# Kernel optimization log

Measured on AMD Instinct MI355X. Metric: run time of the kernel, lower is better.

## Reference

```python
"""Hybrid streaming encoder trunk, one inference step (DEPTH layers), two request groups sharing weights.

Each layer (macaron, Hymba-style parallel head groups):
  x += 0.5 * SwiGLU_a(RMSNorm(x))
  h  = RMSNorm(x); z = h @ w_in  (one combined projection, columns = [q | k | v | u])
       head group A: sliding-window GQA (window 128 rounded to whole chunks, chunk-causal) with
                     per-head attention sinks, QK-norm and partial rotary on first quarter of head dims
       head group B: multi-scale causal pooling mixer on u (windows 2/4/8/16 per channel group),
                     (mean - u) -> per-group linear map -> per-channel scale
  x += concat(A, B) @ w_out
  x += 0.5 * SwiGLU_b(RMSNorm(x))
  x += sigmoid(RMSNorm(x) @ w_pe_gate) * (p[i] @ w_pe_up)

Inputs:
  x_prompt (BATCH, SEQ, D_MODEL), x_sample (DEC_BATCH, DEC_SEQ, D_MODEL)
  p_prompt (DEPTH, BATCH, SEQ, 256), p_sample (DEPTH, DEC_BATCH, DEC_SEQ, 256)
  cache_k, cache_v (DEPTH, DEC_BATCH, min(WINDOW, PAST_LEN), N_KV_HEADS, HEAD_DIM): post-norm/rotary keys, values
  state_pool (DEPTH, DEC_BATCH, POOL_HIST, POOL_WIDTH): last 15 pooling-mixer input rows
  per-layer weights stacked on a leading DEPTH axis.
Output tuple:
  (y_prompt (BATCH, SEQ, D_MODEL), y_sample (DEC_BATCH, DEC_SEQ, D_MODEL),
   new_k_prompt (DEPTH, BATCH, WINDOW, N_KV_HEADS, HEAD_DIM), new_v_prompt (same),
   new_pool_prompt (DEPTH, BATCH, POOL_HIST, POOL_WIDTH),
   new_k_sample (DEPTH, DEC_BATCH, WINDOW, N_KV_HEADS, HEAD_DIM), new_v_sample (same),
   new_pool_sample (DEPTH, DEC_BATCH, POOL_HIST, POOL_WIDTH))
"""
import jax, jax.numpy as jnp
from jax import lax

D_MODEL = 1024
BATCH = 32
SEQ = 2048
DEPTH = 2
DEC_BATCH = 32
DEC_SEQ = 64
PAST_LEN = 4096

CHUNK = 64
PE_DIM = 256
HEAD_DIM = 64
ATTN_WIDTH = D_MODEL // 2
N_HEADS = ATTN_WIDTH // HEAD_DIM
N_KV_HEADS = max(1, N_HEADS // 4)
GQA_GROUP = N_HEADS // N_KV_HEADS
POOL_WIDTH = D_MODEL - ATTN_WIDTH
POOL_WINDOWS = (2, 4, 8, 16)
N_POOL_GROUPS = len(POOL_WINDOWS)
POOL_GROUP = POOL_WIDTH // N_POOL_GROUPS
POOL_HIST = max(POOL_WINDOWS) - 1
MIX_WIDTH = ATTN_WIDTH + POOL_WIDTH
WINDOW = 128
WIN_CHUNKS = WINDOW // CHUNK
ROPE_DIM = HEAD_DIM // 4
ROPE_THETA = 500000.0
D_FF = ((8 * D_MODEL // 3 + 255) // 256) * 256
EPS = 1e-6
NEG = -1e30
Q_COLS = N_HEADS * HEAD_DIM
KV_COLS = N_KV_HEADS * HEAD_DIM
IN_COLS = Q_COLS + 2 * KV_COLS + POOL_WIDTH


def rmsnorm(x, g):
    xf = x.astype(jnp.float32)
    y = xf * lax.rsqrt(jnp.mean(xf * xf, axis=-1, keepdims=True) + EPS)
    return (y * g.astype(jnp.float32)).astype(x.dtype)


def swiglu(h, w_in, w_out):
    gate, up = jnp.split(h @ w_in, 2, axis=-1)
    return (jax.nn.silu(gate) * up) @ w_out


def rope_partial(x, pos):
    half = ROPE_DIM // 2
    inv = jnp.power(jnp.float32(ROPE_THETA), -jnp.arange(half, dtype=jnp.float32) / half)
    ang = pos.astype(jnp.float32)[:, None] * inv[None, :]
    cos = jnp.cos(ang)[:, None, :]
    sin = jnp.sin(ang)[:, None, :]
    xf = x.astype(jnp.float32)
    x1, x2, rest = xf[..., :half], xf[..., half:ROPE_DIM], xf[..., ROPE_DIM:]
    out = jnp.concatenate([x1 * cos - x2 * sin, x2 * cos + x1 * sin, rest], axis=-1)
    return out.astype(x.dtype)


def mixer_inputs(h, w_in, q_norm, k_norm, pos):
    B, T, _ = h.shape
    z = h @ w_in
    q, k, v, u = jnp.split(z, [Q_COLS, Q_COLS + KV_COLS, Q_COLS + 2 * KV_COLS], axis=-1)
    q = rope_partial(rmsnorm(q.reshape(B, T, N_HEADS, HEAD_DIM), q_norm), pos)
    k = rope_partial(rmsnorm(k.reshape(B, T, N_KV_HEADS, HEAD_DIM), k_norm), pos)
    v = v.reshape(B, T, N_KV_HEADS, HEAD_DIM)
    return q, k, v, u


def attend(q, k, v, valid, sinks):
    B, N, Lq = q.shape[:3]
    qg = q.reshape(B, N, Lq, N_KV_HEADS, GQA_GROUP, HEAD_DIM)
    s = jnp.einsum('bnqhgd,bnshd->bnhgqs', qg, k).astype(jnp.float32) * (HEAD_DIM ** -0.5)
    s = jnp.where(valid[None, :, None, None, None, :], s, NEG)
    sink = jnp.broadcast_to(sinks.astype(jnp.float32).reshape(1, 1, N_KV_HEADS, GQA_GROUP, 1, 1),
                            s.shape[:-1] + (1,))
    pr = jax.nn.softmax(jnp.concatenate([s, sink], axis=-1), axis=-1)[..., :-1]
    o = jnp.einsum('bnhgqs,bnshd->bnqhgd', pr.astype(v.dtype), v)
    return o.reshape(B, N, Lq, ATTN_WIDTH)


def window_attn_prompt(q, k, v, sinks):
    B, T = q.shape[:2]
    NC = T // CHUNK
    pad = WIN_CHUNKS * CHUNK

    def band(x):
        xp = jnp.pad(x, ((0, 0), (pad, 0), (0, 0), (0, 0)))
        xc = xp.reshape(B, NC + WIN_CHUNKS, CHUNK, N_KV_HEADS, HEAD_DIM)
        return jnp.concatenate([xc[:, j:j + NC] for j in range(WIN_CHUNKS + 1)], axis=2)

    kb, vb = band(k), band(v)
    key_pos = (jnp.arange(NC)[:, None] * CHUNK - pad
               + jnp.arange((WIN_CHUNKS + 1) * CHUNK)[None, :])
    o = attend(q.reshape(B, NC, CHUNK, N_HEADS, HEAD_DIM), kb, vb, key_pos >= 0, sinks)
    return o.reshape(B, T, ATTN_WIDTH)


def window_attn_cached(q, k_all, v_all, sinks):
    B, T = q.shape[:2]
    Lk = k_all.shape[1]
    o = attend(q[:, None], k_all[:, None], v_all[:, None], jnp.ones((1, Lk), dtype=bool), sinks)
    return o.reshape(B, T, ATTN_WIDTH)


def pool_mix(u_ext, pos, w_pool, pool_scale):
    B = u_ext.shape[0]
    T = pos.shape[0]
    uf = u_ext.astype(jnp.float32)
    cs = jnp.concatenate([jnp.zeros_like(uf[:, :1]), lax.cumsum(uf, axis=1)], axis=1)
    end = cs[:, POOL_HIST + 1:]
    means = []
    for gi, w in enumerate(POOL_WINDOWS):
        sl = slice(gi * POOL_GROUP, (gi + 1) * POOL_GROUP)
        start = cs[:, POOL_HIST + 1 - w:POOL_HIST + 1 - w + T, sl]
        cnt = jnp.minimum(pos + 1, w).astype(jnp.float32)[:, None]
        means.append((end[..., sl] - start) / cnt)
    d = (jnp.concatenate(means, axis=-1) - uf[:, POOL_HIST:]).astype(u_ext.dtype)
    d = d.reshape(B, T, N_POOL_GROUPS, POOL_GROUP)
    y = jnp.einsum('btgc,gcd->btgd', d, w_pool).reshape(B, T, POOL_WIDTH)
    return y * pool_scale


def run_layer(x, pe, pos, k_hist, v_hist, u_hist, wts, i):
    x = x + 0.5 * swiglu(rmsnorm(x, wts['norm_ffa'][i]), wts['w_ffa_in'][i], wts['w_ffa_out'][i])
    h = rmsnorm(x, wts['norm_mix'][i])
    q, k, v, u = mixer_inputs(h, wts['w_in'][i], wts['q_norm'][i], wts['k_norm'][i], pos)
    if k_hist is None:
        a = window_attn_prompt(q, k, v, wts['sinks'][i])
        k_all, v_all = k, v
        u_ext = jnp.pad(u, ((0, 0), (POOL_HIST, 0), (0, 0)))
    else:
        k_all = jnp.concatenate([k_hist, k], axis=1)
        v_all = jnp.concatenate([v_hist, v], axis=1)
        a = window_attn_cached(q, k_all, v_all, wts['sinks'][i])
        u_ext = jnp.concatenate([u_hist, u], axis=1)
    m = pool_mix(u_ext, pos, wts['w_pool'][i], wts['pool_scale'][i])
    x = x + jnp.concatenate([a, m], axis=-1) @ wts['w_out'][i]
    x = x + 0.5 * swiglu(rmsnorm(x, wts['norm_ffb'][i]), wts['w_ffb_in'][i], wts['w_ffb_out'][i])
    gate = jax.nn.sigmoid(rmsnorm(x, wts['norm_pe'][i]) @ wts['w_pe_gate'][i])
    x = x + gate * (pe @ wts['w_pe_up'][i])
    return x, k_all[:, -WINDOW:], v_all[:, -WINDOW:], u_ext[:, -POOL_HIST:]


def setup_inputs(seed: int = 0) -> dict:
    key = jax.random.key(seed)
    ks = iter(jax.random.split(key, 32))

    def nrm(shape, scale):
        return jax.random.normal(next(ks), shape, jnp.float32) * scale

    win_rows = min(WINDOW, PAST_LEN)
    return {
        "x_prompt": nrm((BATCH, SEQ, D_MODEL), 1.0),
        "x_sample": nrm((DEC_BATCH, DEC_SEQ, D_MODEL), 1.0),
        "p_prompt": nrm((DEPTH, BATCH, SEQ, PE_DIM), 1.0),
        "p_sample": nrm((DEPTH, DEC_BATCH, DEC_SEQ, PE_DIM), 1.0),
        "cache_k": nrm((DEPTH, DEC_BATCH, win_rows, N_KV_HEADS, HEAD_DIM), 1.0),
        "cache_v": nrm((DEPTH, DEC_BATCH, win_rows, N_KV_HEADS, HEAD_DIM), 1.0),
        "state_pool": nrm((DEPTH, DEC_BATCH, POOL_HIST, POOL_WIDTH), 1.0),
        "norm_ffa": 1.0 + nrm((DEPTH, D_MODEL), 0.05),
        "w_ffa_in": nrm((DEPTH, D_MODEL, 2 * D_FF), D_MODEL ** -0.5),
        "w_ffa_out": nrm((DEPTH, D_FF, D_MODEL), D_FF ** -0.5),
        "norm_mix": 1.0 + nrm((DEPTH, D_MODEL), 0.05),
        "w_in": nrm((DEPTH, D_MODEL, IN_COLS), D_MODEL ** -0.5),
        "q_norm": 1.0 + nrm((DEPTH, HEAD_DIM), 0.05),
        "k_norm": 1.0 + nrm((DEPTH, HEAD_DIM), 0.05),
        "sinks": nrm((DEPTH, N_HEADS), 1.0),
        "w_pool": nrm((DEPTH, N_POOL_GROUPS, POOL_GROUP, POOL_GROUP), POOL_GROUP ** -0.5),
        "pool_scale": 1.0 + nrm((DEPTH, POOL_WIDTH), 0.05),
        "w_out": nrm((DEPTH, MIX_WIDTH, D_MODEL), MIX_WIDTH ** -0.5),
        "norm_ffb": 1.0 + nrm((DEPTH, D_MODEL), 0.05),
        "w_ffb_in": nrm((DEPTH, D_MODEL, 2 * D_FF), D_MODEL ** -0.5),
        "w_ffb_out": nrm((DEPTH, D_FF, D_MODEL), D_FF ** -0.5),
        "norm_pe": 1.0 + nrm((DEPTH, D_MODEL), 0.05),
        "w_pe_gate": nrm((DEPTH, D_MODEL, D_MODEL), D_MODEL ** -0.5),
        "w_pe_up": nrm((DEPTH, PE_DIM, D_MODEL), PE_DIM ** -0.5),
    }


def reference(x_prompt, x_sample, p_prompt, p_sample, cache_k, cache_v, state_pool,
              norm_ffa, w_ffa_in, w_ffa_out, norm_mix, w_in, q_norm, k_norm, sinks,
              w_pool, pool_scale, w_out, norm_ffb, w_ffb_in, w_ffb_out,
              norm_pe, w_pe_gate, w_pe_up):
    wts = dict(norm_ffa=norm_ffa, w_ffa_in=w_ffa_in, w_ffa_out=w_ffa_out,
               norm_mix=norm_mix, w_in=w_in, q_norm=q_norm, k_norm=k_norm, sinks=sinks,
               w_pool=w_pool, pool_scale=pool_scale, w_out=w_out,
               norm_ffb=norm_ffb, w_ffb_in=w_ffb_in, w_ffb_out=w_ffb_out,
               norm_pe=norm_pe, w_pe_gate=w_pe_gate, w_pe_up=w_pe_up)
    pos_p = jnp.arange(x_prompt.shape[1], dtype=jnp.int32)
    pos_s = PAST_LEN + jnp.arange(x_sample.shape[1], dtype=jnp.int32)
    xp, xs = x_prompt, x_sample
    kp, vp, up, ksm, vsm, usm = [], [], [], [], [], []
    for i in range(DEPTH):
        xp, k1, v1, u1 = run_layer(xp, p_prompt[i], pos_p, None, None, None, wts, i)
        xs, k2, v2, u2 = run_layer(xs, p_sample[i], pos_s, cache_k[i], cache_v[i], state_pool[i], wts, i)
        kp.append(k1); vp.append(v1); up.append(u1)
        ksm.append(k2); vsm.append(v2); usm.append(u2)
    return (xp, xs, jnp.stack(kp), jnp.stack(vp), jnp.stack(up),
            jnp.stack(ksm), jnp.stack(vsm), jnp.stack(usm))
```

## Files before the change

### kernel.hip

```cpp
#include <hip/hip_runtime.h>
#include <hip/hip_cooperative_groups.h>
#include <cstdio>
#include <cstdint>
namespace cg = cooperative_groups;
namespace pg8 {
#define PG8_LAS __attribute__((address_space(3)))
typedef unsigned short bf16_t;
typedef short bf16x8 __attribute__((ext_vector_type(8)));
typedef float f32x4 __attribute__((ext_vector_type(4)));
typedef unsigned u32x4 __attribute__((ext_vector_type(4)));
constexpr int BM = 256, BK = 64, HALF = 128, HTB = HALF * BK * 2  , STAGE_BYTES = 8 * HTB, NXCD = 8, WGM = 8;

__host__ __device__ __forceinline__ int lds_byte(int r, int c) { const int st = (r >> 4) * 2 + (c >> 5), rr = r & 15, cc = c & 31, ob = rr * 64 + cc * 2; return st * 1024 + (ob ^ (((ob >> 9) & 1) << 5)); }
__host__ __device__ __forceinline__ void stage_rc(int b, int& R, int& C) { const int st = b / 1024, sb = b % 1024, swz = sb ^ (((sb >> 9) & 1) << 5); R = (st >> 1) * 16 + swz / 64; C = (st & 1) * 32 + (swz % 64) / 2; }
__host__ __device__ __forceinline__ int perm32(int rho) { const int n = rho >> 4, i = rho & 15; return 8 * (i >> 2) + 4 * n + (i & 3); }

struct Unit { int pm, pn; };
struct Gemm { const bf16_t* A; const bf16_t* Bt; int M, N, K; };

struct StaticOrder {
    int nM, nN, nwg, G, c;
    __host__ __device__ void init(int M, int N, int G_, int c_) { nM = M / BM; nN = N / BM; nwg = nM * nN; G = G_; c = c_; }
    __host__ __device__ bool next(int i, Unit& u) const {
        const long L = (long)i * G + c; if (L >= nwg) return false;
// ... 128 lines not shown
}

#define LAS __attribute__((address_space(3)))
using pg8::f32x4; using pg8::u32x4; using pg8::bf16_t; using pg8::bf16x8; using pg8::Unit;
typedef float f32x2 __attribute__((ext_vector_type(2)));
typedef __bf16 bf16x2_t __attribute__((ext_vector_type(2)));
typedef unsigned u32x2 __attribute__((ext_vector_type(2)));
constexpr int DM = 1024, DFF = 2816, NFF2 = 5632, NIN = 1280, PED = 256;
constexpr int MP = 65536, MS = 2048, MT = MP + MS;
constexpr int NB = 32, SEQ = 2048, DSEQ = 64, NLAYER = 2;
constexpr float EPS = 1e-6f, LOG2E = 1.4426950408889634f;
constexpr size_t MiB = 1u << 20;
constexpr size_t WL_FFA_IN = 0, WL_FFA_OUT = 11 * MiB, WL_IN = WL_FFA_OUT + 5 * MiB + MiB / 2, WL_OUT = WL_IN + 2 * MiB + MiB / 2, WL_FFB_IN = WL_OUT + 2 * MiB,
                 WL_FFB_OUT = WL_FFB_IN + 11 * MiB, WL_PEG = WL_FFB_OUT + 5 * MiB + MiB / 2, WL_PEU = WL_PEG + 2 * MiB, WL_POOL = WL_PEU + MiB / 2, WL_STRIDE = 41 * MiB;
static_assert(WL_POOL + 131072 <= WL_STRIDE, "weights map");
constexpr size_t WS_W = 0, WS_XB = 82 * MiB, WS_ACT = 214 * MiB, WS_Z = WS_ACT, WS_MIX = WS_ACT + 165 * MiB, WS_U = WS_ACT, WS_PB = 577 * MiB, WS_SSQ = 643 * MiB, WS_ROPE = 646 * MiB, WS_XB2 = 647 * MiB, WS_END = 779 * MiB;
static_assert((size_t)MT * DM * 2 == 132 * MiB && (size_t)MT * DFF * 2 == 363 * MiB && (size_t)MT * NIN * 2 == 165 * MiB && (size_t)2 * MT * PED * 2 == 66 * MiB, "buffer sizes");
constexpr size_t O_Y = 0, O_KP = (size_t)MT * DM, O_VP = O_KP + 1048576, O_UP = O_VP + 1048576, O_KS = O_UP + 491520, O_VS = O_KS + 1048576, O_US = O_VS + 1048576, O_END = O_US + 491520;

struct Params {
    const float* in[24]; float* out; unsigned char* ws;
};
enum { I_XP = 0, I_XS, I_PP, I_PS, I_CK, I_CV, I_SP, I_NFFA, I_WFFA_IN, I_WFFA_OUT, I_NMIX, I_WIN, I_QN, I_KN, I_SINK, I_WPOOL, I_PSCALE, I_WOUT, I_NFFB, I_WFFB_IN, I_WFFB_OUT, I_NPE, I_WPEG, I_WPEU };

__device__ __forceinline__ unsigned pk2(float lo, float hi) { f32x2 v = {lo, hi}; bf16x2_t b = __builtin_convertvector(v, bf16x2_t); return __builtin_bit_cast(unsigned, b); }
__device__ __forceinline__ float bflo(unsigned w) { return __uint_as_float(w << 16); }
__device__ __forceinline__ float bfhi(unsigned w) { return __uint_as_float(w & 0xffff0000u); }
__device__ __forceinline__ float rstd_of(const float* ssq, int row) { return __builtin_amdgcn_rsqf(ssq[row] * (1.0f / 1024.0f) + EPS); }
__device__ __forceinline__ float silu_f(float g) { return g * __builtin_amdgcn_rcpf(1.0f + __builtin_amdgcn_exp2f(-LOG2E * g)); }
__device__ __forceinline__ float sigm_f(float g) { return __builtin_amdgcn_rcpf(1.0f + __builtin_amdgcn_exp2f(-LOG2E * g)); }
__device__ __forceinline__ float wave_sum(float v) {
// ... 142 lines not shown
    for (int t = gt; t < NLAYER * MT * 32; t += NGT) {
        const int o8 = t & 31, m = (t >> 5) % MT, l = (t >> 5) / MT;
        const float* src = ((m < MP) ? p.in[I_PP] + ((size_t)l * MP + m) * PED : p.in[I_PS] + ((size_t)l * MS + (m - MP)) * PED) + 8 * o8;
        const f32x4 a = *(const f32x4*)src, b = *(const f32x4*)(src + 4);
        u32x4 o; o.x = pk2(a[0], a[1]); o.y = pk2(a[2], a[3]); o.z = pk2(b[0], b[1]); o.w = pk2(b[2], b[3]);
        *(u32x4*)(pb + ((size_t)l * MT + m) * PED + 8 * o8) = o;
    }
    float* rope = (float*)(ws + WS_ROPE);
    for (int t = gt; t < 2112 * 8; t += NGT) {
        const int i = t & 7, idx = t >> 3, pos = idx < 2048 ? idx : 4096 + idx - 2048;
        const float ang = (float)pos * rope_inv(i); float c, s; sincos_d(ang, c, s);
        rope[idx * 16 + i] = c; rope[idx * 16 + 8 + i] = s;
    }
}

constexpr int KROW = 72, VROW = 200, DROW = 520;
constexpr int LK_OFF = 0, LV_OFF = 2 * 192 * KROW * 2, LMIX_END = LV_OFF + 2 * 64 * VROW * 2;
static_assert(LMIX_END <= 131072 && 64 * DROW * 2 <= 131072, "mixer LDS");
__device__ __forceinline__ bf16x8 pack8(const float* v) { u32x4 w; w.x = pk2(v[0], v[1]); w.y = pk2(v[2], v[3]); w.z = pk2(v[4], v[5]); w.w = pk2(v[6], v[7]); return __builtin_bit_cast(bf16x8, w); }
__device__ __forceinline__ void unpack8(u32x4 w, float* v) { v[0] = bflo(w.x); v[1] = bfhi(w.x); v[2] = bflo(w.y); v[3] = bfhi(w.y); v[4] = bflo(w.z); v[5] = bfhi(w.z); v[6] = bflo(w.w); v[7] = bfhi(w.w); }
__device__ __forceinline__ void loadu(const bf16_t* z, const float* sp, bool is_s, int c, int tok0, int c0, int t, float* u) {
    const int ps = c * 64 + t;
    if (t >= 0 || (!is_s && ps >= 0)) unpack8(*(const u32x4*)(z + (size_t)(tok0 + t) * NIN + 768 + c0), u);
    else if (is_s) { const f32x4 a = *(const f32x4*)(sp + (15 + t) * 512), bb = *(const f32x4*)(sp + (15 + t) * 512 + 4); u[0] = a[0]; u[1] = a[1]; u[2] = a[2]; u[3] = a[3]; u[4] = bb[0]; u[5] = bb[1]; u[6] = bb[2]; u[7] = bb[3]; }
    else {
#pragma unroll
        for (int i = 0; i < 8; ++i) u[i] = 0.f; }
}
__device__ __forceinline__ void mixer_unit(const Params& p, int layer, int cu, LAS unsigned char* L) {
    int tid_ = threadIdx.x; asm volatile("" : "+v"(tid_));
    const int tid = tid_, lane = tid & 63, wave = __builtin_amdgcn_readfirstlane(tid >> 6);
    const bool is_s = cu >= 1024;
    const int b = is_s ? cu - 1024 : (cu >> 5), c = is_s ? 0 : (cu & 31);
    const int tok0 = is_s ? MP + b * 64 : b * SEQ + c * 64;
    const int kstart = is_s ? 0 : (c >= 2 ? 0 : (2 - c) * 64);
    const int pidx0 = is_s ? 2048 : c * 64;
    const bf16_t* z = (const bf16_t*)(p.ws + WS_Z); bf16_t* mix = (bf16_t*)(p.ws + WS_MIX);
    const float* rope = (const float*)(p.ws + WS_ROPE);
    {
        const int sub = tid & 7;
        float kn[8];
#pragma unroll
        for (int i = 0; i < 8; ++i) kn[i] = p.in[I_KN][layer * 64 + sub * 8 + i];
#pragma unroll 1
        for (int pass = 0; pass < 6; ++pass) {
            const int kvh = pass / 3, seg = pass % 3, kk = seg * 64 + (tid >> 3);
            if (seg * 64 < kstart) continue;
            float v[8], vv[8];
            if (is_s && seg < 2) {
                const size_t o = ((((size_t)layer * NB + b) * 128 + kk) * 2 + kvh) * 64 + sub * 8;
                const f32x4 a0 = *(const f32x4*)(p.in[I_CK] + o), a1 = *(const f32x4*)(p.in[I_CK] + o + 4), c0 = *(const f32x4*)(p.in[I_CV] + o), c1 = *(const f32x4*)(p.in[I_CV] + o + 4);
#pragma unroll
                for (int i = 0; i < 4; ++i) { v[i] = a0[i]; v[4 + i] = a1[i]; vv[i] = c0[i]; vv[4 + i] = c1[i]; }
            } else {
                const size_t zr = (size_t)(tok0 + kk - 128) * NIN;
                unpack8(*(const u32x4*)(z + zr + 512 + kvh * 64 + sub * 8), v); unpack8(*(const u32x4*)(z + zr + 640 + kvh * 64 + sub * 8), vv);
                float ss = 0.f;
#pragma unroll
                for (int i = 0; i < 8; ++i) ss += v[i] * v[i];
                ss += __shfl_xor(ss, 1); ss += __shfl_xor(ss, 2); ss += __shfl_xor(ss, 4);
                const float rs = __builtin_amdgcn_rsqf(ss * (1.0f / 64.0f) + EPS);
                const float* rt = rope + (size_t)(pidx0 + kk - 128) * 16;
                const f32x4 c0 = *(const f32x4*)rt, c1 = *(const f32x4*)(rt + 4), s0 = *(const f32x4*)(rt + 8), s1 = *(const f32x4*)(rt + 12);
#pragma unroll
                for (int i = 0; i < 8; ++i) {
                    v[i] = v[i] * rs * kn[i];
                    const float pv = __shfl_xor(v[i], 1); const float cs = i < 4 ? c0[i & 3] : c1[i & 3], sn = i < 4 ? s0[i & 3] : s1[i & 3];
                    if (sub == 0) v[i] = v[i] * cs - pv * sn; else if (sub == 1) v[i] = v[i] * cs + pv * sn;
                }
            }
            *(LAS bf16x8*)(L + LK_OFF + ((kvh * 192 + kk) * KROW + sub * 8) * 2) = pack8(v);
#pragma unroll
            for (int i = 0; i < 8; i += 2) { const unsigned w = pk2(vv[i], vv[i + 1]);
                *(LAS unsigned short*)(L + LV_OFF + ((kvh * 64 + sub * 8 + i) * VROW + kk) * 2) = (unsigned short)(w & 0xffffu);
                *(LAS unsigned short*)(L + LV_OFF + ((kvh * 64 + sub * 8 + i + 1) * VROW + kk) * 2) = (unsigned short)(w >> 16); }
            int orow = -1;
            if (is_s) { if (kk >= 64) orow = kk - 64; } else if (c >= 30 && seg == 2) orow = (c - 30) * 64 + (kk - 128);
            if (orow >= 0) {
                const size_t o = ((((size_t)layer * NB + b) * 128 + orow) * 2 + kvh) * 64 + sub * 8;
                float* ok = p.out + (is_s ? O_KS : O_KP) + o; float* ov = p.out + (is_s ? O_VS : O_VP) + o;
                *(f32x4*)ok = (f32x4){v[0], v[1], v[2], v[3]}; *(f32x4*)(ok + 4) = (f32x4){v[4], v[5], v[6], v[7]};
                *(f32x4*)ov = (f32x4){vv[0], vv[1], vv[2], vv[3]}; *(f32x4*)(ov + 4) = (f32x4){vv[4], vv[5], vv[6], vv[7]};
            }
        }
    }
    __syncthreads();
    {
        const int h = wave, kvh = h >> 2, q16 = lane & 15, quad = lane >> 4;
        const float sinkv = p.in[I_SINK][layer * 8 + h] * LOG2E;
        float gq0[8], gq1[8];
#pragma unroll
        for (int i = 0; i < 8; ++i) { gq0[i] = p.in[I_QN][layer * 64 + 8 * quad + i]; gq1[i] = p.in[I_QN][layer * 64 + 32 + 8 * quad + i]; }
        const LAS unsigned char* Kb = L + LK_OFF + ((kvh * 192 + q16) * KROW + 8 * quad) * 2;
        const LAS unsigned char* Vb = L + LV_OFF + ((kvh * 64 + q16) * VROW + 4 * quad) * 2;
#pragma unroll 1
        for (int qb = 0; qb < 4; ++qb) {
            const int row = tok0 + 16 * qb + q16;
            float v0[8], v1[8];
            unpack8(*(const u32x4*)(z + (size_t)row * NIN + h * 64 + 8 * quad), v0); unpack8(*(const u32x4*)(z + (size_t)row * NIN + h * 64 + 32 + 8 * quad), v1);
            float ss = 0.f;
#pragma unroll
            for (int i = 0; i < 8; ++i) ss += v0[i] * v0[i] + v1[i] * v1[i];
            ss += __shfl_xor(ss, 16); ss += __shfl_xor(ss, 32);
            const float rs = __builtin_amdgcn_rsqf(ss * (1.0f / 64.0f) + EPS);
            const float* rt = rope + (size_t)(pidx0 + 16 * qb + q16) * 16;
            const f32x4 c0 = *(const f32x4*)rt, c1 = *(const f32x4*)(rt + 4), s0 = *(const f32x4*)(rt + 8), s1 = *(const f32x4*)(rt + 12);
            constexpr float QS = 0.125f * LOG2E;
#pragma unroll
            for (int i = 0; i < 8; ++i) {
                v0[i] = v0[i] * rs * gq0[i]; v1[i] = v1[i] * rs * gq1[i] * QS;
                const float pv = __shfl_xor(v0[i], 16); const float cs = i < 4 ? c0[i & 3] : c1[i & 3], sn = i < 4 ? s0[i & 3] : s1[i & 3];
                if (quad == 0) v0[i] = v0[i] * cs - pv * sn; else if (quad == 1) v0[i] = v0[i] * cs + pv * sn;
                v0[i] *= QS;
            }
            const bf16x8 qf0 = pack8(v0), qf1 = pack8(v1);
            f32x4 s[12];
#pragma unroll
            for (int kt = 0; kt < 12; ++kt) {
                if (16 * kt >= kstart) {
                    const bf16x8 k0 = *(const LAS bf16x8*)(Kb + kt * 16 * KROW * 2), k1 = *(const LAS bf16x8*)(Kb + kt * 16 * KROW * 2 + 64);
                    s[kt] = __builtin_amdgcn_mfma_f32_16x16x32_bf16(k0, qf0, (f32x4){0.f, 0.f, 0.f, 0.f}, 0, 0, 0);
                    s[kt] = __builtin_amdgcn_mfma_f32_16x16x32_bf16(k1, qf1, s[kt], 0, 0, 0);
                } else s[kt] = (f32x4){-1e30f, -1e30f, -1e30f, -1e30f};
            }
            float mx = sinkv;
#pragma unroll
            for (int kt = 0; kt < 12; ++kt) mx = fmaxf(fmaxf(mx, fmaxf(s[kt][0], s[kt][1])), fmaxf(s[kt][2], s[kt][3]));
            mx = fmaxf(mx, __shfl_xor(mx, 16)); mx = fmaxf(mx, __shfl_xor(mx, 32));
            float l = 0.f;
#pragma unroll
            for (int kt = 0; kt < 12; ++kt)
#pragma unroll
                for (int j = 0; j < 4; ++j) { s[kt][j] = __builtin_amdgcn_exp2f(s[kt][j] - mx); l += s[kt][j]; }
            l += __shfl_xor(l, 16); l += __shfl_xor(l, 32);
            l += __builtin_amdgcn_exp2f(sinkv - mx);
            f32x4 o[4];
#pragma unroll
            for (int dt = 0; dt < 4; ++dt) o[dt] = (f32x4){0.f, 0.f, 0.f, 0.f};
#pragma unroll
            for (int si = 0; si < 6; ++si) {
                if (32 * si >= kstart) {
                    u32x4 pw; pw.x = pk2(s[2 * si][0], s[2 * si][1]); pw.y = pk2(s[2 * si][2], s[2 * si][3]); pw.z = pk2(s[2 * si + 1][0], s[2 * si + 1][1]); pw.w = pk2(s[2 * si + 1][2], s[2 * si + 1][3]);
                    const bf16x8 pf = __builtin_bit_cast(bf16x8, pw);
#pragma unroll
                    for (int dt = 0; dt < 4; ++dt) {
                        const u32x2 a = *(const LAS u32x2*)(Vb + (dt * 16 * VROW + 32 * si) * 2), bq = *(const LAS u32x2*)(Vb + (dt * 16 * VROW + 32 * si + 16) * 2);
                        const u32x4 vw = {a.x, a.y, bq.x, bq.y};
                        o[dt] = __builtin_amdgcn_mfma_f32_16x16x32_bf16(__builtin_bit_cast(bf16x8, vw), pf, o[dt], 0, 0, 0);
                    }
                }
            }
            const float inv = 1.0f / l;
#pragma unroll
            for (int dt = 0; dt < 4; ++dt) { u32x2 w; w.x = pk2(o[dt][0] * inv, o[dt][1] * inv); w.y = pk2(o[dt][2] * inv, o[dt][3] * inv);
                *(u32x2*)(mix + (size_t)row * DM + h * 64 + 16 * dt + 4 * quad) = w; }
        }
    }
    __syncthreads();
    {
        const int oct = tid & 63, tg = tid >> 6, c0 = 8 * oct, g = oct >> 4, w = 2 << g, t0 = 8 * tg;
        const float* sp = p.in[I_SP] + ((size_t)layer * NB + b) * 15 * 512 + c0;
        float sum[8];
#pragma unroll
        for (int i = 0; i < 8; ++i) sum[i] = 0.f;
#pragma unroll 1
        for (int j = 1; j < 16; ++j) if (j < w) { float u[8]; loadu(z, sp, is_s, c, tok0, c0, t0 - j, u);
#pragma unroll
            for (int i = 0; i < 8; ++i) sum[i] += u[i]; }
#pragma unroll 1
        for (int ti = 0; ti < 8; ++ti) {
            const int t = t0 + ti; float u[8]; loadu(z, sp, is_s, c, tok0, c0, t, u);
            const int cnt = is_s ? w : min(c * 64 + t + 1, w); const float rc = 1.0f / (float)cnt;
            float d[8];
#pragma unroll
            for (int i = 0; i < 8; ++i) { sum[i] += u[i]; d[i] = sum[i] * rc - u[i]; }
            *(LAS bf16x8*)(L + (t * DROW + c0) * 2) = pack8(d);
            if (t >= 49 && (is_s || c == 31)) { float* o = p.out + (is_s ? O_US : O_UP) + (((size_t)layer * NB + b) * 15 + (t - 49)) * 512 + c0;
                *(f32x4*)o = (f32x4){u[0], u[1], u[2], u[3]}; *(f32x4*)(o + 4) = (f32x4){u[4], u[5], u[6], u[7]}; }
            float ul[8]; loadu(z, sp, is_s, c, tok0, c0, t - w + 1, ul);
#pragma unroll
            for (int i = 0; i < 8; ++i) sum[i] -= ul[i];
        }
    }
    __syncthreads();
    {
        const int g = wave >> 1, th = wave & 1, q16 = lane & 15, quad = lane >> 4;
        bf16x8 dfr[2][4];
#pragma unroll
        for (int tb = 0; tb < 2; ++tb)
#pragma unroll
            for (int ks = 0; ks < 4; ++ks) dfr[tb][ks] = *(const LAS bf16x8*)(L + ((32 * th + 16 * tb + q16) * DROW + 128 * g + 32 * ks + 8 * quad) * 2);
        const bf16_t* wp = (const bf16_t*)(p.ws + WS_W + (size_t)layer * WL_STRIDE + WL_POOL) + (size_t)g * 128 * 128;
#pragma unroll 2
        for (int nt = 0; nt < 8; ++nt) {
            bf16x8 wf[4];
#pragma unroll
            for (int ks = 0; ks < 4; ++ks) wf[ks] = *(const bf16x8*)(wp + (16 * nt + q16) * 128 + 32 * ks + 8 * quad);
#pragma unroll
            for (int tb = 0; tb < 2; ++tb) {
                f32x4 o = (f32x4){0.f, 0.f, 0.f, 0.f};
#pragma unroll
// ... 17 lines not shown
    prologue(p, L);
    grid.sync();
#pragma unroll 1
    for (int layer = 0; layer < NLAYER; ++layer) {
        { PHASE_VARS pg8::Gemm g{ly == 0 ? xb : (const bf16_t*)(ws + WS_XB2), (const bf16_t*)(wl + WL_FFA_IN), MT, NFF2, DM}; pg8::StaticOrder S; S.init(MT, NFF2, G, c); EpiSwiglu E{act, sq};
          pg8::gemm_phase<EpiSwiglu, pg8::StaticOrder, true, true>(L, g, S, E); }
        grid.sync();
        { PHASE_VARS pg8::Gemm g{act, (const bf16_t*)(wl + WL_FFA_OUT), MT, DM, DFF}; pg8::StaticOrder S; S.init(MT, DM, G, c);
          EpiResid<0> E{ly == 0 ? xb : (const bf16_t*)(ws + WS_XB2), xb, nullptr, sq + MT, 0.5f, nullptr, nullptr};
          pg8::gemm_phase<EpiResid<0>, pg8::StaticOrder, true, true>(L, g, S, E); }
        grid.sync();
        { PHASE_VARS pg8::Gemm g{xb, (const bf16_t*)(wl + WL_IN), MT, NIN, DM}; pg8::StaticOrder S; S.init(MT, NIN, G, c); EpiStore E{zb, NIN, sq + MT};
          pg8::gemm_phase<EpiStore, pg8::StaticOrder, true, true>(L, g, S, E); }
        grid.sync();
#pragma unroll 1
        for (int cu = c; cu < 1056; cu += G) mixer_unit(p, layer, cu, L);
        grid.sync();
        { PHASE_VARS pg8::Gemm g{mixb, (const bf16_t*)(wl + WL_OUT), MT, DM, DM}; pg8::StaticOrder S; S.init(MT, DM, G, c);
          EpiResid<0> E{xb, xb, nullptr, sq + 2 * MT, 1.0f, nullptr, nullptr};
          pg8::gemm_phase<EpiResid<0>, pg8::StaticOrder, true, true>(L, g, S, E); }
        grid.sync();
        { PHASE_VARS pg8::Gemm g{xb, (const bf16_t*)(wl + WL_FFB_IN), MT, NFF2, DM}; pg8::StaticOrder S; S.init(MT, NFF2, G, c); EpiSwiglu E{act, sq + 2 * MT};
          pg8::gemm_phase<EpiSwiglu, pg8::StaticOrder, true, true>(L, g, S, E); }
        grid.sync();
        { PHASE_VARS pg8::Gemm g{act, (const bf16_t*)(wl + WL_FFB_OUT), MT, DM, DFF}; pg8::StaticOrder S; S.init(MT, DM, G, c);
          EpiResid<0> E{xb, xb, nullptr, sq + 3 * MT, 0.5f, nullptr, nullptr};
          pg8::gemm_phase<EpiResid<0>, pg8::StaticOrder, true, true>(L, g, S, E); }
        grid.sync();
        { PHASE_VARS pg8::Gemm g{(const bf16_t*)(ws + WS_PB) + (size_t)ly * MT * PED, (const bf16_t*)(wl + WL_PEU), MT, DM, PED}; pg8::StaticOrder S; S.init(MT, DM, G, c); EpiStore E{ub, DM, nullptr};
          pg8::gemm_phase<EpiStore, pg8::StaticOrder, true, true>(L, g, S, E); }
        { PHASE_VARS pg8::Gemm g{xb, (const bf16_t*)(wl + WL_PEG), MT, DM, DM}; pg8::StaticOrder S; S.init(MT, DM, G, c);
          EpiResid<1> E{xb, (bf16_t*)(ws + WS_XB2), ly + 1 < NLAYER ? nullptr : xres, sq + 4 * MT, 1.0f, ub, sq + 3 * MT};
          pg8::gemm_phase<EpiResid<1>, pg8::StaticOrder, true, true>(L, g, S, E); }
        if (layer + 1 < NLAYER) grid.sync();
    }
}

extern "C" void kernel_launch(void* const* d_in, const int* in_sizes, int n_in, void* d_out, int out_size, void* d_ws, size_t ws_size, hipStream_t stream) {
    static int grid = 0;
    if (grid == 0) {
        if (n_in != 24 || in_sizes[0] != MP * DM || (size_t)out_size != O_END || ws_size < WS_END) { fprintf(stderr, "kernel_launch: unexpected shapes (n_in %d, in0 %d, out %d, ws %zu)\n", n_in, n_in > 0 ? in_sizes[0] : -1, out_size, ws_size); grid = -1; return; }
        int dev = 0, cus = 0, per_cu = 0;
        if (hipGetDevice(&dev) != hipSuccess || hipDeviceGetAttribute(&cus, hipDeviceAttributeMultiprocessorCount, dev) != hipSuccess) { grid = -1; return; }
        if (hipFuncSetAttribute((const void*)hymba_fwd, hipFuncAttributeMaxDynamicSharedMemorySize, LDS_BYTES) != hipSuccess) { fprintf(stderr, "kernel_launch: hipFuncSetAttribute failed\n"); grid = -1; return; }
        if (hipOccupancyMaxActiveBlocksPerMultiprocessor(&per_cu, (const void*)hymba_fwd, 512, LDS_BYTES) != hipSuccess || per_cu < 1) { fprintf(stderr, "kernel_launch: occupancy query says %d\n", per_cu); per_cu = 1; }
        (void)hipGetLastError();
        grid = cus * 1;
// ... 10 lines not shown
```

Measured before the change: 6.843 ms.

## Restructure mixer unit loads, use transpose LDS reads, overlap PE-up GEMM

```diff
diff --git a/kernel.hip b/kernel.hip
--- a/kernel.hip
+++ b/kernel.hip
@@ -166,7 +166,7 @@
 constexpr size_t WL_FFA_IN = 0, WL_FFA_OUT = 11 * MiB, WL_IN = WL_FFA_OUT + 5 * MiB + MiB / 2, WL_OUT = WL_IN + 2 * MiB + MiB / 2, WL_FFB_IN = WL_OUT + 2 * MiB,
                  WL_FFB_OUT = WL_FFB_IN + 11 * MiB, WL_PEG = WL_FFB_OUT + 5 * MiB + MiB / 2, WL_PEU = WL_PEG + 2 * MiB, WL_POOL = WL_PEU + MiB / 2, WL_STRIDE = 41 * MiB;
 static_assert(WL_POOL + 131072 <= WL_STRIDE, "weights map");
-constexpr size_t WS_W = 0, WS_XB = 82 * MiB, WS_ACT = 214 * MiB, WS_Z = WS_ACT, WS_MIX = WS_ACT + 165 * MiB, WS_U = WS_ACT, WS_PB = 577 * MiB, WS_SSQ = 643 * MiB, WS_ROPE = 646 * MiB, WS_XB2 = 647 * MiB, WS_END = 779 * MiB;
+constexpr size_t WS_W = 0, WS_XB = 82 * MiB, WS_ACT = 214 * MiB, WS_Z = WS_ACT, WS_MIX = WS_ACT + 165 * MiB, WS_U = WS_ACT, WS_PB = 577 * MiB, WS_SSQ = 643 * MiB, WS_ROPE = 646 * MiB, WS_XB2 = 647 * MiB, WS_U2 = 779 * MiB, WS_END = 911 * MiB;
 static_assert((size_t)MT * DM * 2 == 132 * MiB && (size_t)MT * DFF * 2 == 363 * MiB && (size_t)MT * NIN * 2 == 165 * MiB && (size_t)2 * MT * PED * 2 == 66 * MiB, "buffer sizes");
 constexpr size_t O_Y = 0, O_KP = (size_t)MT * DM, O_VP = O_KP + 1048576, O_UP = O_VP + 1048576, O_KS = O_UP + 491520, O_VS = O_KS + 1048576, O_US = O_VS + 1048576, O_END = O_US + 491520;
 
@@ -339,19 +339,45 @@
     }
 }
 
-constexpr int KROW = 72, VROW = 200, DROW = 520;
-constexpr int LK_OFF = 0, LV_OFF = 2 * 192 * KROW * 2, LMIX_END = LV_OFF + 2 * 64 * VROW * 2;
+constexpr int KROW = 72, DROW = 520;
+constexpr int LK_OFF = 0, LV_OFF = 2 * 192 * KROW * 2, LMIX_END = 2 * LV_OFF;
 static_assert(LMIX_END <= 131072 && 64 * DROW * 2 <= 131072, "mixer LDS");
+typedef short v4i16_t __attribute__((ext_vector_type(4)));
+__device__ __forceinline__ u32x2 tr_read(const LAS unsigned char* q) { const v4i16_t r = __builtin_amdgcn_ds_read_tr16_b64_v4i16((LAS v4i16_t*)q); return __builtin_bit_cast(u32x2, r); }
 __device__ __forceinline__ bf16x8 pack8(const float* v) { u32x4 w; w.x = pk2(v[0], v[1]); w.y = pk2(v[2], v[3]); w.z = pk2(v[4], v[5]); w.w = pk2(v[6], v[7]); return __builtin_bit_cast(bf16x8, w); }
 __device__ __forceinline__ void unpack8(u32x4 w, float* v) { v[0] = bflo(w.x); v[1] = bfhi(w.x); v[2] = bflo(w.y); v[3] = bfhi(w.y); v[4] = bflo(w.z); v[5] = bfhi(w.z); v[6] = bflo(w.w); v[7] = bfhi(w.w); }
-__device__ __forceinline__ void loadu(const bf16_t* z, const float* sp, bool is_s, int c, int tok0, int c0, int t, float* u) {
-    const int ps = c * 64 + t;
-    if (t >= 0 || (!is_s && ps >= 0)) unpack8(*(const u32x4*)(z + (size_t)(tok0 + t) * NIN + 768 + c0), u);
-    else if (is_s) { const f32x4 a = *(const f32x4*)(sp + (15 + t) * 512), bb = *(const f32x4*)(sp + (15 + t) * 512 + 4); u[0] = a[0]; u[1] = a[1]; u[2] = a[2]; u[3] = a[3]; u[4] = bb[0]; u[5] = bb[1]; u[6] = bb[2]; u[7] = bb[3]; }
-    else {
-#pragma unroll
-        for (int i = 0; i < 8; ++i) u[i] = 0.f; }
-}
+
+template <int W> __device__ __forceinline__ void pool_stage(const Params& p, const bf16_t* z, int layer, bool is_s, int b, int c, int tok0, int g, int half, int lane, LAS unsigned char* L) {
+    const int oct = lane & 15, tq = lane >> 4, c0 = 128 * g + 8 * oct, t0 = 32 * half + 8 * tq;
+    const float* sp = p.in[I_SP] + ((size_t)layer * NB + b) * 15 * 512 + c0;
+    u32x4 raw[W + 7];
+#pragma unroll
+    for (int j = 0; j < W + 7; ++j) {
+        const int t = t0 - (W - 1) + j;
+        u32x4 r = {0u, 0u, 0u, 0u};
+        if (t >= 0 || (!is_s && c * 64 + t >= 0)) r = *(const u32x4*)(z + (size_t)(tok0 + t) * NIN + 768 + c0);
+        else if (is_s) { const f32x4 a = *(const f32x4*)(sp + (15 + t) * 512), bb = *(const f32x4*)(sp + (15 + t) * 512 + 4); r.x = pk2(a[0], a[1]); r.y = pk2(a[2], a[3]); r.z = pk2(bb[0], bb[1]); r.w = pk2(bb[2], bb[3]); }
+        raw[j] = r;
+    }
+    float sum[8];
+#pragma unroll
+    for (int i = 0; i < 8; ++i) sum[i] = 0.f;
+#pragma unroll
+    for (int j = 0; j < W - 1; ++j) { float u[8]; unpack8(raw[j], u);
+#pragma unroll
+        for (int i = 0; i < 8; ++i) sum[i] += u[i]; }
+#pragma unroll
+    for (int ti = 0; ti < 8; ++ti) {
+        const int t = t0 + ti; float u[8], ul[8], d[8]; unpack8(raw[W - 1 + ti], u); unpack8(raw[ti], ul);
+        const int cnt = is_s ? W : min(c * 64 + t + 1, W); const float rc = 1.0f / (float)cnt;
+#pragma unroll
+        for (int i = 0; i < 8; ++i) { sum[i] += u[i]; d[i] = sum[i] * rc - u[i]; sum[i] -= ul[i]; }
+        *(LAS bf16x8*)(L + (t * DROW + c0) * 2) = pack8(d);
+        if (t >= 49 && (is_s || c == 31)) { float* o = p.out + (is_s ? O_US : O_UP) + (((size_t)layer * NB + b) * 15 + (t - 49)) * 512 + c0;
+            *(f32x4*)o = (f32x4){u[0], u[1], u[2], u[3]}; *(f32x4*)(o + 4) = (f32x4){u[4], u[5], u[6], u[7]}; }
+    }
+}
+
 __device__ __forceinline__ void mixer_unit(const Params& p, int layer, int cu, LAS unsigned char* L) {
     int tid_ = threadIdx.x; asm volatile("" : "+v"(tid_));
     const int tid = tid_, lane = tid & 63, wave = __builtin_amdgcn_readfirstlane(tid >> 6);
@@ -362,154 +388,155 @@
     const int pidx0 = is_s ? 2048 : c * 64;
     const bf16_t* z = (const bf16_t*)(p.ws + WS_Z); bf16_t* mix = (bf16_t*)(p.ws + WS_MIX);
     const float* rope = (const float*)(p.ws + WS_ROPE);
+    const int q16 = lane & 15, quad = lane >> 4, h = wave, kvhq = h >> 2;
+    const int piece = tid & 31, rsub = tid >> 5, sub = piece & 7, kvh = (piece >> 3) & 1; const bool isK = piece < 16;
+    const int klo = is_s ? 128 : kstart, npass = (192 - klo) >> 4;
+    u32x4 raw[12], qraw[4][2];
+#pragma unroll
+    for (int ps = 0; ps < 12; ++ps) if (ps < npass) raw[ps] = *(const u32x4*)(z + (size_t)(tok0 + klo + 16 * ps + rsub - 128) * NIN + 512 + piece * 8);
+    if (is_s) {
+#pragma unroll 1
+        for (int ps = 0; ps < 8; ++ps) {
+            const int kk = 16 * ps + rsub; const size_t o = ((((size_t)layer * NB + b) * 128 + kk) * 2 + kvh) * 64 + sub * 8;
+            const float* src = (isK ? p.in[I_CK] : p.in[I_CV]) + o;
+            const f32x4 a0 = *(const f32x4*)src, a1 = *(const f32x4*)(src + 4);
+            float v[8] = {a0[0], a0[1], a0[2], a0[3], a1[0], a1[1], a1[2], a1[3]};
+            *(LAS bf16x8*)(L + (isK ? LK_OFF : LV_OFF) + ((kvh * 192 + kk) * KROW + sub * 8) * 2) = pack8(v);
+            if (kk >= 64) { float* dst = p.out + (isK ? O_KS : O_VS) + ((((size_t)layer * NB + b) * 128 + (kk - 64)) * 2 + kvh) * 64 + sub * 8; *(f32x4*)dst = a0; *(f32x4*)(dst + 4) = a1; }
+        }
+    }
     {
-        const int sub = tid & 7;
         float kn[8];
 #pragma unroll
         for (int i = 0; i < 8; ++i) kn[i] = p.in[I_KN][layer * 64 + sub * 8 + i];
-#pragma unroll 1
-        for (int pass = 0; pass < 6; ++pass) {
-            const int kvh = pass / 3, seg = pass % 3, kk = seg * 64 + (tid >> 3);
-            if (seg * 64 < kstart) continue;
-            float v[8], vv[8];
-            if (is_s && seg < 2) {
-                const size_t o = ((((size_t)layer * NB + b) * 128 + kk) * 2 + kvh) * 64 + sub * 8;
-                const f32x4 a0 = *(const f32x4*)(p.in[I_CK] + o), a1 = *(const f32x4*)(p.in[I_CK] + o + 4), c0 = *(const f32x4*)(p.in[I_CV] + o), c1 = *(const f32x4*)(p.in[I_CV] + o + 4);
-#pragma unroll
-                for (int i = 0; i < 4; ++i) { v[i] = a0[i]; v[4 + i] = a1[i]; vv[i] = c0[i]; vv[4 + i] = c1[i]; }
-            } else {
-                const size_t zr = (size_t)(tok0 + kk - 128) * NIN;
-                unpack8(*(const u32x4*)(z + zr + 512 + kvh * 64 + sub * 8), v); unpack8(*(const u32x4*)(z + zr + 640 + kvh * 64 + sub * 8), vv);
-                float ss = 0.f;
-#pragma unroll
-                for (int i = 0; i < 8; ++i) ss += v[i] * v[i];
-                ss += __shfl_xor(ss, 1); ss += __shfl_xor(ss, 2); ss += __shfl_xor(ss, 4);
-                const float rs = __builtin_amdgcn_rsqf(ss * (1.0f / 64.0f) + EPS);
+#pragma unroll
+        for (int ps = 0; ps < 12; ++ps) if (ps < npass) {
+            const int kk = klo + 16 * ps + rsub;
+            float v[8]; unpack8(raw[ps], v);
+            float ss = 0.f;
+#pragma unroll
+            for (int i = 0; i < 8; ++i) ss += v[i] * v[i];
+            ss += __shfl_xor(ss, 1); ss += __shfl_xor(ss, 2); ss += __shfl_xor(ss, 4);
+            const float rs = __builtin_amdgcn_rsqf(ss * (1.0f / 64.0f) + EPS);
+            float pv[8];
+#pragma unroll
+            for (int i = 0; i < 8; ++i) { if (isK) v[i] = v[i] * rs * kn[i]; pv[i] = __shfl_xor(v[i], 1); }
+            if (isK && sub < 2) {
                 const float* rt = rope + (size_t)(pidx0 + kk - 128) * 16;
                 const f32x4 c0 = *(const f32x4*)rt, c1 = *(const f32x4*)(rt + 4), s0 = *(const f32x4*)(rt + 8), s1 = *(const f32x4*)(rt + 12);
 #pragma unroll
-                for (int i = 0; i < 8; ++i) {
-                    v[i] = v[i] * rs * kn[i];
-                    const float pv = __shfl_xor(v[i], 1); const float cs = i < 4 ? c0[i & 3] : c1[i & 3], sn = i < 4 ? s0[i & 3] : s1[i & 3];
-                    if (sub == 0) v[i] = v[i] * cs - pv * sn; else if (sub == 1) v[i] = v[i] * cs + pv * sn;
-                }
-            }
-            *(LAS bf16x8*)(L + LK_OFF + ((kvh * 192 + kk) * KROW + sub * 8) * 2) = pack8(v);
-#pragma unroll
-            for (int i = 0; i < 8; i += 2) { const unsigned w = pk2(vv[i], vv[i + 1]);
-                *(LAS unsigned short*)(L + LV_OFF + ((kvh * 64 + sub * 8 + i) * VROW + kk) * 2) = (unsigned short)(w & 0xffffu);
-                *(LAS unsigned short*)(L + LV_OFF + ((kvh * 64 + sub * 8 + i + 1) * VROW + kk) * 2) = (unsigned short)(w >> 16); }
+                for (int i = 0; i < 8; ++i) { const float cs = i < 4 ? c0[i & 3] : c1[i & 3], sn = i < 4 ? s0[i & 3] : s1[i & 3]; v[i] = (sub == 0) ? v[i] * cs - pv[i] * sn : v[i] * cs + pv[i] * sn; }
+            }
+            *(LAS bf16x8*)(L + (isK ? LK_OFF : LV_OFF) + ((kvh * 192 + kk) * KROW + sub * 8) * 2) = pack8(v);
             int orow = -1;
-            if (is_s) { if (kk >= 64) orow = kk - 64; } else if (c >= 30 && seg == 2) orow = (c - 30) * 64 + (kk - 128);
+            if (is_s) orow = kk - 64; else if (c >= 30 && kk >= 128) orow = (c - 30) * 64 + (kk - 128);
             if (orow >= 0) {
-                const size_t o = ((((size_t)layer * NB + b) * 128 + orow) * 2 + kvh) * 64 + sub * 8;
-                float* ok = p.out + (is_s ? O_KS : O_KP) + o; float* ov = p.out + (is_s ? O_VS : O_VP) + o;
-                *(f32x4*)ok = (f32x4){v[0], v[1], v[2], v[3]}; *(f32x4*)(ok + 4) = (f32x4){v[4], v[5], v[6], v[7]};
-                *(f32x4*)ov = (f32x4){vv[0], vv[1], vv[2], vv[3]}; *(f32x4*)(ov + 4) = (f32x4){vv[4], vv[5], vv[6], vv[7]};
+                float* dst = p.out + (isK ? (is_s ? O_KS : O_KP) : (is_s ? O_VS : O_VP)) + ((((size_t)layer * NB + b) * 128 + orow) * 2 + kvh) * 64 + sub * 8;
+                *(f32x4*)dst = (f32x4){v[0], v[1], v[2], v[3]}; *(f32x4*)(dst + 4) = (f32x4){v[4], v[5], v[6], v[7]};
             }
         }
     }
-    __syncthreads();
+#pragma unroll
+    for (int qb = 0; qb < 4; ++qb) { const bf16_t* qp = z + (size_t)(tok0 + 16 * qb + q16) * NIN + h * 64 + 8 * quad; qraw[qb][0] = *(const u32x4*)qp; qraw[qb][1] = *(const u32x4*)(qp + 32); }
+    bf16x8 qf[4][2];
     {
-        const int h = wave, kvh = h >> 2, q16 = lane & 15, quad = lane >> 4;
-        const float sinkv = p.in[I_SINK][layer * 8 + h] * LOG2E;
         float gq0[8], gq1[8];
 #pragma unroll
         for (int i = 0; i < 8; ++i) { gq0[i] = p.in[I_QN][layer * 64 + 8 * quad + i]; gq1[i] = p.in[I_QN][layer * 64 + 32 + 8 * quad + i]; }
-        const LAS unsigned char* Kb = L + LK_OFF + ((kvh * 192 + q16) * KROW + 8 * quad) * 2;
-        const LAS unsigned char* Vb = L + LV_OFF + ((kvh * 64 + q16) * VROW + 4 * quad) * 2;
-#pragma unroll 1
+        constexpr float QS = 0.125f * LOG2E;
+#pragma unroll
         for (int qb = 0; qb < 4; ++qb) {
-            const int row = tok0 + 16 * qb + q16;
-            float v0[8], v1[8];
-            unpack8(*(const u32x4*)(z + (size_t)row * NIN + h * 64 + 8 * quad), v0); unpack8(*(const u32x4*)(z + (size_t)row * NIN + h * 64 + 32 + 8 * quad), v1);
+            float v0[8], v1[8]; unpack8(qraw[qb][0], v0); unpack8(qraw[qb][1], v1);
             float ss = 0.f;
 #pragma unroll
             for (int i = 0; i < 8; ++i) ss += v0[i] * v0[i] + v1[i] * v1[i];
             ss += __shfl_xor(ss, 16); ss += __shfl_xor(ss, 32);
             const float rs = __builtin_amdgcn_rsqf(ss * (1.0f / 64.0f) + EPS);
-            const float* rt = rope + (size_t)(pidx0 + 16 * qb + q16) * 16;
-            const f32x4 c0 = *(const f32x4*)rt, c1 = *(const f32x4*)(rt + 4), s0 = *(const f32x4*)(rt + 8), s1 = *(const f32x4*)(rt + 12);
-            constexpr float QS = 0.125f * LOG2E;
-#pragma unroll
-            for (int i = 0; i < 8; ++i) {
-                v0[i] = v0[i] * rs * gq0[i]; v1[i] = v1[i] * rs * gq1[i] * QS;
-                const float pv = __shfl_xor(v0[i], 16); const float cs = i < 4 ? c0[i & 3] : c1[i & 3], sn = i < 4 ? s0[i & 3] : s1[i & 3];
-                if (quad == 0) v0[i] = v0[i] * cs - pv * sn; else if (quad == 1) v0[i] = v0[i] * cs + pv * sn;
-                v0[i] *= QS;
-            }
-            const bf16x8 qf0 = pack8(v0), qf1 = pack8(v1);
-            f32x4 s[12];
+            float pv[8];
+#pragma unroll
+            for (int i = 0; i < 8; ++i) { v0[i] = v0[i] * rs * gq0[i]; v1[i] = v1[i] * rs * gq1[i] * QS; pv[i] = __shfl_xor(v0[i], 16); }
+            if (quad < 2) {
+                const float* rt = rope + (size_t)(pidx0 + 16 * qb + q16) * 16;
+                const f32x4 c0 = *(const f32x4*)rt, c1 = *(const f32x4*)(rt + 4), s0 = *(const f32x4*)(rt + 8), s1 = *(const f32x4*)(rt + 12);
+#pragma unroll
+                for (int i = 0; i < 8; ++i) { const float cs = i < 4 ? c0[i & 3] : c1[i & 3], sn = i < 4 ? s0[i & 3] : s1[i & 3]; v0[i] = (quad == 0) ? v0[i] * cs - pv[i] * sn : v0[i] * cs + pv[i] * sn; }
+            }
+#pragma unroll
+            for (int i = 0; i < 8; ++i) v0[i] *= QS;
+            qf[qb][0] = pack8(v0); qf[qb][1] = pack8(v1);
+        }
+    }
+    __syncthreads();
+    {
+        const float sinkv = p.in[I_SINK][layer * 8 + h] * LOG2E;
+        const LAS unsigned char* Kb = L + LK_OFF + ((kvhq * 192 + q16) * KROW + 8 * quad) * 2;
+        const LAS unsigned char* Vb = L + LV_OFF + ((kvhq * 192 + 4 * quad + (q16 >> 2)) * KROW + 4 * (q16 & 3)) * 2;
+#pragma unroll
+        for (int pr = 0; pr < 2; ++pr) {
+            f32x4 s[2][12];
 #pragma unroll
             for (int kt = 0; kt < 12; ++kt) {
                 if (16 * kt >= kstart) {
                     const bf16x8 k0 = *(const LAS bf16x8*)(Kb + kt * 16 * KROW * 2), k1 = *(const LAS bf16x8*)(Kb + kt * 16 * KROW * 2 + 64);
-                    s[kt] = __builtin_amdgcn_mfma_f32_16x16x32_bf16(k0, qf0, (f32x4){0.f, 0.f, 0.f, 0.f}, 0, 0, 0);
-                    s[kt] = __builtin_amdgcn_mfma_f32_16x16x32_bf16(k1, qf1, s[kt], 0, 0, 0);
-                } else s[kt] = (f32x4){-1e30f, -1e30f, -1e30f, -1e30f};
-            }
-            float mx = sinkv;
-#pragma unroll
-            for (int kt = 0; kt < 12; ++kt) mx = fmaxf(fmaxf(mx, fmaxf(s[kt][0], s[kt][1])), fmaxf(s[kt][2], s[kt][3]));
-            mx = fmaxf(mx, __shfl_xor(mx, 16)); mx = fmaxf(mx, __shfl_xor(mx, 32));
-            float l = 0.f;
-#pragma unroll
-            for (int kt = 0; kt < 12; ++kt)
-#pragma unroll
-                for (int j = 0; j < 4; ++j) { s[kt][j] = __builtin_amdgcn_exp2f(s[kt][j] - mx); l += s[kt][j]; }
-            l += __shfl_xor(l, 16); l += __shfl_xor(l, 32);
-            l += __builtin_amdgcn_exp2f(sinkv - mx);
-            f32x4 o[4];
-#pragma unroll
-            for (int dt = 0; dt < 4; ++dt) o[dt] = (f32x4){0.f, 0.f, 0.f, 0.f};
+#pragma unroll
+                    for (int e = 0; e < 2; ++e) { s[e][kt] = __builtin_amdgcn_mfma_f32_16x16x32_bf16(k0, qf[2 * pr + e][0], (f32x4){0.f, 0.f, 0.f, 0.f}, 0, 0, 0);
+                        s[e][kt] = __builtin_amdgcn_mfma_f32_16x16x32_bf16(k1, qf[2 * pr + e][1], s[e][kt], 0, 0, 0); }
+                } else { s[0][kt] = (f32x4){-1e30f, -1e30f, -1e30f, -1e30f}; s[1][kt] = s[0][kt]; }
+            }
+            float inv[2];
+#pragma unroll
+            for (int e = 0; e < 2; ++e) {
+                float mx = sinkv;
+#pragma unroll
+                for (int kt = 0; kt < 12; ++kt) mx = fmaxf(fmaxf(mx, fmaxf(s[e][kt][0], s[e][kt][1])), fmaxf(s[e][kt][2], s[e][kt][3]));
+                mx = fmaxf(mx, __shfl_xor(mx, 16)); mx = fmaxf(mx, __shfl_xor(mx, 32));
+                float l = 0.f;
+#pragma unroll
+                for (int kt = 0; kt < 12; ++kt)
+#pragma unroll
+                    for (int j = 0; j < 4; ++j) { s[e][kt][j] = __builtin_amdgcn_exp2f(s[e][kt][j] - mx); l += s[e][kt][j]; }
+                l += __shfl_xor(l, 16); l += __shfl_xor(l, 32);
+                l += __builtin_amdgcn_exp2f(sinkv - mx);
+                inv[e] = 1.0f / l;
+            }
+            f32x4 o[2][4];
+#pragma unroll
+            for (int e = 0; e < 2; ++e)
+#pragma unroll
+                for (int dt = 0; dt < 4; ++dt) o[e][dt] = (f32x4){0.f, 0.f, 0.f, 0.f};
 #pragma unroll
             for (int si = 0; si < 6; ++si) {
                 if (32 * si >= kstart) {
-                    u32x4 pw; pw.x = pk2(s[2 * si][0], s[2 * si][1]); pw.y = pk2(s[2 * si][2], s[2 * si][3]); pw.z = pk2(s[2 * si + 1][0], s[2 * si + 1][1]); pw.w = pk2(s[2 * si + 1][2], s[2 * si + 1][3]);
-                    const bf16x8 pf = __builtin_bit_cast(bf16x8, pw);
+                    bf16x8 pf[2];
+#pragma unroll
+                    for (int e = 0; e < 2; ++e) { u32x4 pw; pw.x = pk2(s[e][2 * si][0], s[e][2 * si][1]); pw.y = pk2(s[e][2 * si][2], s[e][2 * si][3]); pw.z = pk2(s[e][2 * si + 1][0], s[e][2 * si + 1][1]); pw.w = pk2(s[e][2 * si + 1][2], s[e][2 * si + 1][3]); pf[e] = __builtin_bit_cast(bf16x8, pw); }
 #pragma unroll
                     for (int dt = 0; dt < 4; ++dt) {
-                        const u32x2 a = *(const LAS u32x2*)(Vb + (dt * 16 * VROW + 32 * si) * 2), bq = *(const LAS u32x2*)(Vb + (dt * 16 * VROW + 32 * si + 16) * 2);
-                        const u32x4 vw = {a.x, a.y, bq.x, bq.y};
-                        o[dt] = __builtin_amdgcn_mfma_f32_16x16x32_bf16(__builtin_bit_cast(bf16x8, vw), pf, o[dt], 0, 0, 0);
+                        const u32x2 a = tr_read(Vb + ((32 * si) * KROW + 16 * dt) * 2), bq = tr_read(Vb + ((32 * si + 16) * KROW + 16 * dt) * 2);
+                        const u32x4 vw = {a.x, a.y, bq.x, bq.y}; const bf16x8 vf = __builtin_bit_cast(bf16x8, vw);
+#pragma unroll
+                        for (int e = 0; e < 2; ++e) o[e][dt] = __builtin_amdgcn_mfma_f32_16x16x32_bf16(vf, pf[e], o[e][dt], 0, 0, 0);
                     }
                 }
             }
-            const float inv = 1.0f / l;
-#pragma unroll
-            for (int dt = 0; dt < 4; ++dt) { u32x2 w; w.x = pk2(o[dt][0] * inv, o[dt][1] * inv); w.y = pk2(o[dt][2] * inv, o[dt][3] * inv);
-                *(u32x2*)(mix + (size_t)row * DM + h * 64 + 16 * dt + 4 * quad) = w; }
+#pragma unroll
+            for (int e = 0; e < 2; ++e) { const int row = tok0 + 16 * (2 * pr + e) + q16;
+#pragma unroll
+                for (int dt = 0; dt < 4; ++dt) { u32x2 w; w.x = pk2(o[e][dt][0] * inv[e], o[e][dt][1] * inv[e]); w.y = pk2(o[e][dt][2] * inv[e], o[e][dt][3] * inv[e]);
+                    *(u32x2*)(mix + (size_t)row * DM + h * 64 + 16 * dt + 4 * quad) = w; } }
         }
     }
     __syncthreads();
     {
-        const int oct = tid & 63, tg = tid >> 6, c0 = 8 * oct, g = oct >> 4, w = 2 << g, t0 = 8 * tg;
-        const float* sp = p.in[I_SP] + ((size_t)layer * NB + b) * 15 * 512 + c0;
-        float sum[8];
-#pragma unroll
-        for (int i = 0; i < 8; ++i) sum[i] = 0.f;
-#pragma unroll 1
-        for (int j = 1; j < 16; ++j) if (j < w) { float u[8]; loadu(z, sp, is_s, c, tok0, c0, t0 - j, u);
-#pragma unroll
-            for (int i = 0; i < 8; ++i) sum[i] += u[i]; }
-#pragma unroll 1
-        for (int ti = 0; ti < 8; ++ti) {
-            const int t = t0 + ti; float u[8]; loadu(z, sp, is_s, c, tok0, c0, t, u);
-            const int cnt = is_s ? w : min(c * 64 + t + 1, w); const float rc = 1.0f / (float)cnt;
-            float d[8];
-#pragma unroll
-            for (int i = 0; i < 8; ++i) { sum[i] += u[i]; d[i] = sum[i] * rc - u[i]; }
-            *(LAS bf16x8*)(L + (t * DROW + c0) * 2) = pack8(d);
-            if (t >= 49 && (is_s || c == 31)) { float* o = p.out + (is_s ? O_US : O_UP) + (((size_t)layer * NB + b) * 15 + (t - 49)) * 512 + c0;
-                *(f32x4*)o = (f32x4){u[0], u[1], u[2], u[3]}; *(f32x4*)(o + 4) = (f32x4){u[4], u[5], u[6], u[7]}; }
-            float ul[8]; loadu(z, sp, is_s, c, tok0, c0, t - w + 1, ul);
-#pragma unroll
-            for (int i = 0; i < 8; ++i) sum[i] -= ul[i];
-        }
+        const int g = wave >> 1, half = wave & 1;
+        if (g == 0) pool_stage<2>(p, z, layer, is_s, b, c, tok0, g, half, lane, L);
+        else if (g == 1) pool_stage<4>(p, z, layer, is_s, b, c, tok0, g, half, lane, L);
+        else if (g == 2) pool_stage<8>(p, z, layer, is_s, b, c, tok0, g, half, lane, L);
+        else pool_stage<16>(p, z, layer, is_s, b, c, tok0, g, half, lane, L);
     }
     __syncthreads();
     {
-        const int g = wave >> 1, th = wave & 1, q16 = lane & 15, quad = lane >> 4;
+        const int g = wave >> 1, th = wave & 1;
         bf16x8 dfr[2][4];
 #pragma unroll
         for (int tb = 0; tb < 2; ++tb)
@@ -557,7 +584,7 @@
           pg8::gemm_phase<EpiStore, pg8::StaticOrder, true, true>(L, g, S, E); }
         grid.sync();
 #pragma unroll 1
-        for (int cu = c; cu < 1056; cu += G) mixer_unit(p, layer, cu, L);
+        for (int cu = c; cu < 1056; cu += G) { const int un = (G == 256 && cu < 1024) ? ((cu & 255) << 2) + (cu >> 8) : cu; mixer_unit(p, layer, un, L); }
         grid.sync();
         { PHASE_VARS pg8::Gemm g{mixb, (const bf16_t*)(wl + WL_OUT), MT, DM, DM}; pg8::StaticOrder S; S.init(MT, DM, G, c);
           EpiResid<0> E{xb, xb, nullptr, sq + 2 * MT, 1.0f, nullptr, nullptr};
@@ -569,11 +596,13 @@
         { PHASE_VARS pg8::Gemm g{act, (const bf16_t*)(wl + WL_FFB_OUT), MT, DM, DFF}; pg8::StaticOrder S; S.init(MT, DM, G, c);
           EpiResid<0> E{xb, xb, nullptr, sq + 3 * MT, 0.5f, nullptr, nullptr};
           pg8::gemm_phase<EpiResid<0>, pg8::StaticOrder, true, true>(L, g, S, E); }
+        if (G == 256 ? c >= 32 : true) { PHASE_VARS pg8::Gemm g{(const bf16_t*)(ws + WS_PB) + (size_t)ly * MT * PED, (const bf16_t*)(wl + WL_PEU), MT, DM, PED}; pg8::StaticOrder S;
+          if (G == 256) S.init(MT, DM, 224, c - 32); else S.init(MT, DM, G, c);
+          EpiStore E{(bf16_t*)(ws + WS_U2), DM, nullptr};
+          pg8::gemm_phase<EpiStore, pg8::StaticOrder, true, true>(L, g, S, E); }
         grid.sync();
-        { PHASE_VARS pg8::Gemm g{(const bf16_t*)(ws + WS_PB) + (size_t)ly * MT * PED, (const bf16_t*)(wl + WL_PEU), MT, DM, PED}; pg8::StaticOrder S; S.init(MT, DM, G, c); EpiStore E{ub, DM, nullptr};
-          pg8::gemm_phase<EpiStore, pg8::StaticOrder, true, true>(L, g, S, E); }
         { PHASE_VARS pg8::Gemm g{xb, (const bf16_t*)(wl + WL_PEG), MT, DM, DM}; pg8::StaticOrder S; S.init(MT, DM, G, c);
-          EpiResid<1> E{xb, (bf16_t*)(ws + WS_XB2), ly + 1 < NLAYER ? nullptr : xres, sq + 4 * MT, 1.0f, ub, sq + 3 * MT};
+          EpiResid<1> E{xb, (bf16_t*)(ws + WS_XB2), ly + 1 < NLAYER ? nullptr : xres, sq + 4 * MT, 1.0f, (const bf16_t*)(ws + WS_U2), sq + 3 * MT};
           pg8::gemm_phase<EpiResid<1>, pg8::StaticOrder, true, true>(L, g, S, E); }
         if (layer + 1 < NLAYER) grid.sync();
     }
```

After: 6.599 ms. -3.6%, faster.
